# Optimization experiments

Hardware: AMD Instinct MI355X
Metric: run time of the kernel (lower is better)

Reference implementation:

```python
"""One inference step (DEPTH layers) of a hybrid causal decoder trunk serving a prompt group and a sample group.

Layer (pre-RMSNorm, plain residual adds):
  xn = rmsnorm(h)
  one combined input projection xn @ w_in -> [GLU pair for mixer A (2*C_A) | u,v for mixer B (2*C_B) | branch gates (2*D_MODEL)]
  mixer A (Conformer conv module): GLU -> causal depthwise conv (width 31) -> LayerNorm over channels -> swish -> pointwise C_A->D_MODEL
  mixer B (chunked gMLP spatial gating): gelu -> u, v halves; u * (W_s[h] LN(v) + b[h]) over 128-position chunks, W_s lower-triangular per head group; -> pointwise C_B->D_MODEL
  merge: sigmoid(gate_A) * y_A + sigmoid(gate_B) * y_B, then one output projection D_MODEL->D_MODEL
  h = h + merge
  channel mixer (ConvFFN): up-projection to [a | b] (2*D_FF), causal depthwise conv (width 3) on a, gelu(conv(a)) * b, down-projection
  h = h + ffn
Final RMSNorm.

Inputs:
  x_prompt        (BATCH, SEQ, D_MODEL)            positions 0..SEQ-1
  x_sample        (DEC_BATCH, DEC_SEQ, D_MODEL)    positions PAST_LEN..PAST_LEN+DEC_SEQ-1
  state_conv_a    (DEPTH, DEC_BATCH, CONV_A_W-1, C_A)   last 30 GLU rows (mixer A conv input)
  state_ffn_conv  (DEPTH, DEC_BATCH, CONV_F_W-1, D_FF)  last 2 up-projected gate rows (ConvFFN conv input)
  weights with leading DEPTH axis (final norm gain: (D_MODEL,))
Outputs (tuple):
  y_prompt              (BATCH, SEQ, D_MODEL)
  y_sample              (DEC_BATCH, DEC_SEQ, D_MODEL)
  new_conv_a_prompt     (DEPTH, BATCH, CONV_A_W-1, C_A)
  new_conv_a_sample     (DEPTH, DEC_BATCH, CONV_A_W-1, C_A)
  new_chunk_v_sample    (DEPTH, DEC_BATCH, DEC_SEQ, C_B)   normalised v rows of the chunk opened at PAST_LEN
  new_ffn_conv_prompt   (DEPTH, BATCH, CONV_F_W-1, D_FF)
  new_ffn_conv_sample   (DEPTH, DEC_BATCH, CONV_F_W-1, D_FF)
"""
import jax, jax.numpy as jnp
from jax import lax

D_MODEL = 1024
BATCH = 8
SEQ = 2048
DEPTH = 1
DEC_BATCH = 128
DEC_SEQ = 4

C_A = D_MODEL
C_B = D_MODEL
CONV_A_W = 31
CHUNK = 128
H_B = 8
HD_B = C_B // H_B
D_FF = ((8 * D_MODEL // 3 + 127) // 128) * 128
CONV_F_W = 3
EPS = 1e-6
N_IN = 2 * C_A + 2 * C_B + 2 * D_MODEL


def _rmsnorm(x, g):
    xf = x.astype(jnp.float32)
    y = xf * lax.rsqrt(jnp.mean(xf * xf, axis=-1, keepdims=True) + EPS)
    return (y * g.astype(jnp.float32)).astype(x.dtype)


def _layernorm(x, g, b):
    xf = x.astype(jnp.float32)
    mu = jnp.mean(xf, axis=-1, keepdims=True)
    xc = xf - mu
    var = jnp.mean(xc * xc, axis=-1, keepdims=True)
    y = xc * lax.rsqrt(var + EPS) * g.astype(jnp.float32) + b.astype(jnp.float32)
    return y.astype(x.dtype)


def _causal_dwconv(x_full, w, b):
    c = x_full.shape[-1]
    out = lax.conv_general_dilated(
        x_full, w[:, None, :].astype(x_full.dtype), window_strides=(1,), padding='VALID',
        dimension_numbers=('NWC', 'WIO', 'NWC'), feature_group_count=c)
    return out + b.astype(out.dtype)


def _chunk_spatial_mix(v, w_s, b_s):
    n, t, c = v.shape
    L = min(t, CHUNK)
    t_pad = -(-t // L) * L
    if t_pad != t:
        v = jnp.pad(v, ((0, 0), (0, t_pad - t), (0, 0)))
    nc = t_pad // L
    vh = v.reshape(n, nc, L, H_B, HD_B)
    mask = jnp.tril(jnp.ones((L, L), dtype=bool))
    w = jnp.where(mask[None], w_s[:, :L, :L], 0.0).astype(v.dtype)
    bias = jnp.transpose(b_s[:, :L])[None, None, :, :, None].astype(v.dtype)
    s = jnp.einsum('hts,ncshd->ncthd', w, vh) + bias
    return s.reshape(n, t_pad, c)[:, :t]


def _token_mixers(xn, conv_prev, w_in, dw_a, b_dw_a, ln_a_g, ln_a_b, w_a_out,
                  ln_b_g, ln_b_b, w_s, b_s, w_b_out, w_out):
    proj = xn @ w_in.astype(xn.dtype)
    pa, pb, pg = jnp.split(proj, [2 * C_A, 2 * C_A + 2 * C_B], axis=-1)
    a_val, a_gate = jnp.split(pa, 2, axis=-1)
    glu = a_val * jax.nn.sigmoid(a_gate)
    glu_full = jnp.concatenate([conv_prev.astype(glu.dtype), glu], axis=1)
    conv_new = glu_full[:, -(CONV_A_W - 1):]
    ca = _causal_dwconv(glu_full, dw_a, b_dw_a)
    y_a = jax.nn.silu(_layernorm(ca, ln_a_g, ln_a_b)) @ w_a_out.astype(xn.dtype)
    z = jax.nn.gelu(pb, approximate=False)
    u, v = jnp.split(z, 2, axis=-1)
    v_n = _layernorm(v, ln_b_g, ln_b_b)
    y_b = (u * _chunk_spatial_mix(v_n, w_s, b_s)) @ w_b_out.astype(xn.dtype)
    g_a, g_b = jnp.split(jax.nn.sigmoid(pg), 2, axis=-1)
    out = (g_a * y_a + g_b * y_b) @ w_out.astype(xn.dtype)
    return out, conv_new, v_n


def _conv_ffn(xn, ffn_prev, w_up, dw_f, b_dw_f, w_down):
    h = xn @ w_up.astype(xn.dtype)
    a, b = jnp.split(h, 2, axis=-1)
    a_full = jnp.concatenate([ffn_prev.astype(a.dtype), a], axis=1)
    ffn_new = a_full[:, -(CONV_F_W - 1):]
    ac = _causal_dwconv(a_full, dw_f, b_dw_f)
    return (jax.nn.gelu(ac, approximate=False) * b) @ w_down.astype(xn.dtype), ffn_new


def setup_inputs(seed: int = 0) -> dict:
    key = jax.random.key(seed)
    ks = jax.random.split(key, 24)
    f32 = jnp.float32
    nrm = lambda k, shape, s: jax.random.normal(k, shape, f32) * s
    return {
        "x_prompt": nrm(ks[0], (BATCH, SEQ, D_MODEL), 1.0),
        "x_sample": nrm(ks[1], (DEC_BATCH, DEC_SEQ, D_MODEL), 1.0),
        "state_conv_a": nrm(ks[2], (DEPTH, DEC_BATCH, CONV_A_W - 1, C_A), 0.5),
        "state_ffn_conv": nrm(ks[3], (DEPTH, DEC_BATCH, CONV_F_W - 1, D_FF), 1.0),
        "g_mix": 1.0 + nrm(ks[4], (DEPTH, D_MODEL), 0.02),
        "w_in": nrm(ks[5], (DEPTH, D_MODEL, N_IN), D_MODEL ** -0.5),
        "dw_a": nrm(ks[6], (DEPTH, CONV_A_W, C_A), CONV_A_W ** -0.5),
        "b_dw_a": nrm(ks[7], (DEPTH, C_A), 0.01),
        "ln_a_g": 1.0 + nrm(ks[8], (DEPTH, C_A), 0.02),
        "ln_a_b": nrm(ks[9], (DEPTH, C_A), 0.01),
        "w_a_out": nrm(ks[10], (DEPTH, C_A, D_MODEL), C_A ** -0.5),
        "ln_b_g": 1.0 + nrm(ks[11], (DEPTH, C_B), 0.02),
        "ln_b_b": nrm(ks[12], (DEPTH, C_B), 0.01),
        "w_s": nrm(ks[13], (DEPTH, H_B, CHUNK, CHUNK), CHUNK ** -0.5),
        "b_s": 1.0 + nrm(ks[14], (DEPTH, H_B, CHUNK), 0.01),
        "w_b_out": nrm(ks[15], (DEPTH, C_B, D_MODEL), C_B ** -0.5),
        "w_out": nrm(ks[16], (DEPTH, D_MODEL, D_MODEL), D_MODEL ** -0.5),
        "g_ffn": 1.0 + nrm(ks[17], (DEPTH, D_MODEL), 0.02),
        "w_up": nrm(ks[18], (DEPTH, D_MODEL, 2 * D_FF), D_MODEL ** -0.5),
        "dw_f": nrm(ks[19], (DEPTH, CONV_F_W, D_FF), CONV_F_W ** -0.5),
        "b_dw_f": nrm(ks[20], (DEPTH, D_FF), 0.01),
        "w_down": nrm(ks[21], (DEPTH, D_FF, D_MODEL), D_FF ** -0.5),
        "g_final": 1.0 + nrm(ks[22], (D_MODEL,), 0.02),
    }


def reference(x_prompt, x_sample, state_conv_a, state_ffn_conv, g_mix, w_in, dw_a, b_dw_a,
              ln_a_g, ln_a_b, w_a_out, ln_b_g, ln_b_b, w_s, b_s, w_b_out, w_out,
              g_ffn, w_up, dw_f, b_dw_f, w_down, g_final):
    hp, hs = x_prompt, x_sample
    nb = x_prompt.shape[0]
    conv_p_list, conv_s_list, v_s_list, ffn_p_list, ffn_s_list = [], [], [], [], []
    for l in range(DEPTH):
        mix_w = (w_in[l], dw_a[l], b_dw_a[l], ln_a_g[l], ln_a_b[l], w_a_out[l],
                 ln_b_g[l], ln_b_b[l], w_s[l], b_s[l], w_b_out[l], w_out[l])
        ffn_w = (w_up[l], dw_f[l], b_dw_f[l], w_down[l])
        zero_conv = jnp.zeros((nb, CONV_A_W - 1, C_A), hp.dtype)
        zero_ffn = jnp.zeros((nb, CONV_F_W - 1, D_FF), hp.dtype)
        mp, conv_p, _ = _token_mixers(_rmsnorm(hp, g_mix[l]), zero_conv, *mix_w)
        hp = hp + mp
        fp, ffn_p = _conv_ffn(_rmsnorm(hp, g_ffn[l]), zero_ffn, *ffn_w)
        hp = hp + fp
        ms, conv_s, v_s = _token_mixers(_rmsnorm(hs, g_mix[l]), state_conv_a[l], *mix_w)
        hs = hs + ms
        fs, ffn_s = _conv_ffn(_rmsnorm(hs, g_ffn[l]), state_ffn_conv[l], *ffn_w)
        hs = hs + fs
        conv_p_list.append(conv_p)
        conv_s_list.append(conv_s)
        v_s_list.append(v_s)
        ffn_p_list.append(ffn_p)
        ffn_s_list.append(ffn_s)
    y_prompt = _rmsnorm(hp, g_final)
    y_sample = _rmsnorm(hs, g_final)
    new_conv_a_prompt = jnp.stack(conv_p_list, axis=0)
    new_conv_a_sample = jnp.stack(conv_s_list, axis=0)
    new_chunk_v_sample = jnp.stack(v_s_list, axis=0)
    new_ffn_conv_prompt = jnp.stack(ffn_p_list, axis=0)
    new_ffn_conv_sample = jnp.stack(ffn_s_list, axis=0)
    return (y_prompt, y_sample, new_conv_a_prompt, new_conv_a_sample, new_chunk_v_sample,
            new_ffn_conv_prompt, new_ffn_conv_sample)
```

## Files before the change

kernel.hip:

```cpp
#include <hip/hip_runtime.h>
#include <hip/hip_cooperative_groups.h>
#include <cstdio>
#include <cstdint>
namespace cg = cooperative_groups;
namespace pg8 {
#define PG8_LAS __attribute__((address_space(3)))
typedef unsigned short bf16_t;
typedef short bf16x8 __attribute__((ext_vector_type(8)));
typedef float f32x4 __attribute__((ext_vector_type(4)));
typedef unsigned u32x4 __attribute__((ext_vector_type(4)));
constexpr int BM = 256, BK = 64, HALF = 128, HTB = HALF * BK * 2  , STAGE_BYTES = 8 * HTB, NXCD = 8, WGM = 8;

__host__ __device__ __forceinline__ int lds_byte(int r, int c) { const int st = (r >> 4) * 2 + (c >> 5), rr = r & 15, cc = c & 31, ob = rr * 64 + cc * 2; return st * 1024 + (ob ^ (((ob >> 9) & 1) << 5)); }
__host__ __device__ __forceinline__ void stage_rc(int b, int& R, int& C) { const int st = b / 1024, sb = b % 1024, swz = sb ^ (((sb >> 9) & 1) << 5); R = (st >> 1) * 16 + swz / 64; C = (st & 1) * 32 + (swz % 64) / 2; }
__host__ __device__ __forceinline__ int perm32(int rho) { const int n = rho >> 4, i = rho & 15; return 8 * (i >> 2) + 4 * n + (i & 3); }

struct Unit { int pm, pn; };
struct Gemm { const bf16_t* A; const bf16_t* Bt; int M, N, K, lda; };

struct StaticOrder {
    int nM, nN, nwg, G, c;
    __host__ __device__ void init(int M, int N, int G_, int c_) { nM = M / BM; nN = N / BM; nwg = nM * nN; G = G_; c = c_; }
    __host__ __device__ bool next(int i, Unit& u) const {
        const long L = (long)i * G + c; if (L >= nwg) return false;
// ... 228 lines not shown
            PG8_STAGE(PG8_SB(0, 1), b2 + hB, voffB);
            PG8_WAIT_V(6); PG8_BAR; PG8_MMA(1, 1, At, B1); PG8_BAR;
            PG8_LDB(B0, 1, 0); PG8_SCHED; PG8_LDA(At, 1, 0); PG8_STAGE(PG8_SA(0, 1), a2 + hA, voffA);
            PG8_WAIT_L(8); PG8_BAR; PG8_WAIT_L(0); PG8_MMA(0, 0, At, B0); PG8_BAR; PG8_SCHED;
            PG8_LDB(B1, 1, 1); PG8_STAGE(PG8_SB(1, 0), b3, voffB);
            PG8_BAR; PG8_WAIT_L(0); PG8_MMA(0, 1, At, B1); PG8_BAR;
            PG8_LDA(At, 1, 1); PG8_STAGE(PG8_SA(1, 0), a3, voffA);
            PG8_BAR; PG8_WAIT_L(0); PG8_MMA(1, 0, At, B0); PG8_BAR; PG8_SCHED;
            PG8_STAGE(PG8_SB(1, 1), b3 + hB, voffB);
            PG8_WAIT_V(6); PG8_BAR; PG8_MMA(1, 1, At, B1); PG8_BAR;
            }
        }
        if constexpr (ALIGN_EPI) { if (wr == 0) PG8_BAR; }
        if constexpr (!Epi::AFTER_DRAIN) { E(acc, cur, wr, wc, fr, fq); S.done(cur); }
        if (!has_next) break;
#pragma unroll
        for (int a = 0; a < 2; ++a)
#pragma unroll
            for (int b = 0; b < 2; ++b)
#pragma unroll
                for (int m = 0; m < 4; ++m)
#pragma unroll
                    for (int n = 0; n < 2; ++n) acc[a][b][m][n] = (f32x4){0.f, 0.f, 0.f, 0.f};
        cur = nxt; cA = nA; cB = nB; ++ui;
        if constexpr (ALIGN_EPI) { if (wr == 1) PG8_BAR; }
    }
    PG8_WAIT_V(0);
    if constexpr (!ALIGN_EPI) { if (wr == 0) PG8_BAR; }
    PG8_BAR;
    if constexpr (Epi::AFTER_DRAIN) { E.fused(acc, cur, wr, wc, fr, fq, lds, wid, lane); S.done(cur); }
#undef PG8_SA
#undef PG8_SB
#undef PG8_STAGE
#undef PG8_LDA
#undef PG8_LDB
#undef PG8_MMA
#undef PG8_WAIT_V
#undef PG8_WAIT_L
#undef PG8_BAR
#undef PG8_SCHED
}
}

constexpr int DM = 1024, NBP = 8, SEQ = 2048, NBS = 128, TS = 4, MP = NBP * SEQ, MS = NBS * TS, MT = MP + MS;
constexpr int NIN = 6144, DFF = 2816, NUP = 2 * DFF, CAW = 31, HB = 8;
constexpr float EPS = 1e-6f;
constexpr int NWAVES = 8, NTHR = 512;
constexpr size_t O_Y = 0, O_CAP = (size_t)MT * DM, O_CAS = O_CAP + (size_t)NBP * 30 * DM, O_VS = O_CAS + (size_t)NBS * 30 * DM, O_FP = O_VS + (size_t)MS * DM, O_FS = O_FP + (size_t)NBP * 2 * DFF, O_END = O_FS + (size_t)NBS * 2 * DFF;
constexpr size_t MiB = 1u << 20;
constexpr size_t WS_SS1 = 0, WS_SS2 = 128 * 1024, WS_BAR = 512 * 1024;
constexpr size_t WS_WUP = 1 * MiB, WS_WDN = 12 * MiB, WS_WIN = 18 * MiB, WS_WA = 30 * MiB, WS_WB = 32 * MiB, WS_WO = 34 * MiB;
constexpr size_t WS_XN = 36 * MiB;
constexpr size_t WS_GLU = 69 * MiB, WS_UV = 102 * MiB, WS_GG = 168 * MiB;
constexpr size_t WS_MG = WS_GLU;
constexpr size_t WS_ACT = WS_GLU;
constexpr size_t WS_SL = 192 * MiB, WS_SF = 200 * MiB;
constexpr size_t WS_END = WS_SF + (size_t)256 * 4 * DFF * 4;
static_assert(WS_ACT + (size_t)MT * DFF * 2 <= WS_SL && WS_SL + (size_t)256 * 2 * DFF * 4 <= WS_SF && WS_END <= 256 * MiB && WS_GG + (size_t)MT * 2048 * 2 <= 256 * MiB, "d_ws map");
constexpr int LDS_BYTES = 147456;

#define LAS __attribute__((address_space(3)))
typedef unsigned short bf16;
typedef unsigned v4u __attribute__((ext_vector_type(4)));
typedef unsigned v2u __attribute__((ext_vector_type(2)));
typedef float f32x4 __attribute__((ext_vector_type(4)));
typedef float f32x2 __attribute__((ext_vector_type(2)));
typedef short bf16x8 __attribute__((ext_vector_type(8)));
#define LDS_WAIT() asm volatile("s_waitcnt lgkmcnt(0)" ::: "memory")
__device__ __forceinline__ unsigned f2bf(float f) { unsigned u = __builtin_bit_cast(unsigned, f); return (u + 0x7fffu + ((u >> 16) & 1u)) >> 16; }
__device__ __forceinline__ unsigned pk2(float lo, float hi) { return f2bf(lo) | (f2bf(hi) << 16); }
__device__ __forceinline__ float blo(unsigned u) { return __uint_as_float(u << 16); }
__device__ __forceinline__ float bhi(unsigned u) { return __uint_as_float(u & 0xffff0000u); }
__device__ __forceinline__ float sigmf(float x) { return __builtin_amdgcn_rcpf(1.0f + __builtin_amdgcn_exp2f(x * -1.44269504089f)); }
__device__ __forceinline__ float wave_sum(float v) {
#pragma unroll
    for (int o = 1; o < 64; o <<= 1) v += __shfl_xor(v, o);
    return v;
}

struct Args { const float* in[23]; float* out; unsigned char* ws; };
struct Frame { LAS unsigned char* lds; int tid, lane, wave, vcu, G; };
__device__ __forceinline__ Frame phase_frame(const Frame& F0) { Frame F = F0; int t = F0.tid; asm volatile("" : "+v"(t)); F.tid = t; F.lane = t & 63; return F; }

#define XB_TMO      128
#define XB_XCNT(j)  (256  + 64 * (j))
#define XB_XSUB(j)  (1280 + 64 * (j))
#define XB_XGEN(j)  (2304 + 64 * (j))
#define XB_TOP      3328
#define XB_TOPGEN   3392
#define XCD_BAR_WORDS 3456
#define XB_SPIN_CAP (1u << 18)

__device__ __forceinline__ unsigned xb_ld(unsigned* p)              { return __hip_atomic_load(p, __ATOMIC_RELAXED, __HIP_MEMORY_SCOPE_AGENT); }
__device__ __forceinline__ unsigned xb_add(unsigned* p, unsigned v) { return __hip_atomic_fetch_add(p, v, __ATOMIC_RELAXED, __HIP_MEMORY_SCOPE_AGENT); }
__device__ __forceinline__ unsigned xb_xcc_id() { return (unsigned)__builtin_amdgcn_s_getreg((3 << 11) | 20) & 0xFu; }
#define XB_SPIN(cond, bar) do { unsigned _sp = 0; while (cond) { __builtin_amdgcn_s_sleep(1); \
    if ((++_sp & 255u) == 0u) { if (xb_ld(&(bar)[XB_TMO])) break; if (_sp > XB_SPIN_CAP) { atomicAdd(&(bar)[XB_TMO], 1u); break; } } } } while (0)

struct XcdBarrier {
    unsigned* bar; unsigned x;
    volatile LAS unsigned* st;
};

__device__ __forceinline__ XcdBarrier xcd_barrier_post(unsigned* bar, volatile LAS unsigned* st) {
    XcdBarrier b; b.bar = bar; b.x = xb_xcc_id(); b.st = st;
    if (threadIdx.x == 0) (void)xb_add(&bar[XB_XCNT(b.x)], 1u);
    return b;
}
__device__ __forceinline__ void xcd_barrier_complete(unsigned* bar, unsigned x, unsigned& nloc, unsigned& nx) {
    const unsigned G = gridDim.x * gridDim.y * gridDim.z;
    unsigned sum, cnt, mine, sp = 0u;
    for (;;) {
        sum = 0u; cnt = 0u; mine = 0u;
#pragma unroll
        for (unsigned j = 0; j < 16; ++j) { const unsigned c = xb_ld(&bar[XB_XCNT(j)]); sum += c; cnt += (c > 0u) ? 1u : 0u; mine = (j == x) ? c : mine; }
        if (sum == G) break;
        __builtin_amdgcn_s_sleep(1);
        if ((++sp & 255u) == 0u) { if (xb_ld(&bar[XB_TMO])) break; if (sp > XB_SPIN_CAP) { atomicAdd(&bar[XB_TMO], 1u); break; } }
    }
    nloc = mine > 0u ? mine : 1u; nx = cnt > 0u ? cnt : 1u;
}

__device__ __forceinline__ void xcd_barrier(const XcdBarrier& b) {
    asm volatile("s_waitcnt vmcnt(0)" ::: "memory");
    __syncthreads();
    if (threadIdx.x == 0) {
        unsigned* bar = b.bar;
        __builtin_amdgcn_s_waitcnt(0);
        unsigned nloc = b.st[0], nx = b.st[1];
        if (nloc == 0u) { xcd_barrier_complete(bar, b.x, nloc, nx); b.st[0] = nloc; b.st[1] = nx; }
        const unsigned old = xb_add(&bar[XB_XSUB(b.x)], 1u);
        const unsigned gen = old / nloc;
        if (old + 1u == (gen + 1u) * nloc) {
            __builtin_amdgcn_fence(__ATOMIC_RELEASE, "agent");
            asm volatile("s_waitcnt vmcnt(0)" ::: "memory");
            const unsigned og = xb_add(&bar[XB_TOP], 1u);
            const unsigned tg = og / nx;
            if (og + 1u == (tg + 1u) * nx) xb_add(&bar[XB_TOPGEN], 1u);
            else XB_SPIN(xb_ld(&bar[XB_TOPGEN]) == tg, bar);
            __builtin_amdgcn_fence(__ATOMIC_ACQUIRE, "agent");
            xb_add(&bar[XB_XGEN(b.x)], 1u);
            asm volatile("s_waitcnt vmcnt(0)" ::: "memory");
        } else {
            XB_SPIN(xb_ld(&bar[XB_XGEN(b.x)]) == gen, bar);
            __builtin_amdgcn_fence(__ATOMIC_ACQUIRE, "agent");
            asm volatile("s_waitcnt vmcnt(0)" ::: "memory");
        }
    }
    __syncthreads();
}

__device__ __forceinline__ void p0_transpose_item(const float* W, int K, int N, bf16* WT, int mode, const float* kscale, LAS float* scr, int item, int lane) {
    const int nblk = N / 32, kb = item / nblk, nb = item % nblk, k0 = 64 * kb, n0 = 32 * nb;
#pragma unroll 8
    for (int i = 0; i < 32; ++i) { const int kk = 2 * i + (lane >> 5); float v = W[(size_t)(k0 + kk) * N + n0 + (lane & 31)]; if (kscale) v *= kscale[k0 + kk]; scr[kk * 33 + (lane & 31)] = v; }
    LDS_WAIT(); asm volatile("" ::: "memory");
    int n0m = n0;
    if (mode == 1 && n0 < 2048) { const int half = n0 >= 1024 ? 1 : 0, ch = n0 - 1024 * half; n0m = 256 * (ch >> 7) + 128 * half + (ch & 127); }
    if (mode == 2) { const int half = n0 >= 2816 ? 1 : 0, ch = n0 - 2816 * half; n0m = 256 * (ch >> 7) + 128 * half + (ch & 127); }
    const int c = lane & 7;
#pragma unroll
    for (int j = 0; j < 4; ++j) { const int n = (lane >> 3) + 8 * j; const LAS float* s = scr + (8 * c) * 33 + n;
        v4u o; o.x = pk2(s[0 * 33], s[1 * 33]); o.y = pk2(s[2 * 33], s[3 * 33]); o.z = pk2(s[4 * 33], s[5 * 33]); o.w = pk2(s[6 * 33], s[7 * 33]);
        *(v4u*)(WT + (size_t)(n0m + n) * K + k0 + 8 * c) = o; }
    LDS_WAIT(); asm volatile("" ::: "memory");
}
__device__ __forceinline__ void rms_row_to_bf16(const float* xrow, const float* g, bf16* orow, int lane) {
    const f32x4* xr = (const f32x4*)xrow + lane; const f32x4* gr = (const f32x4*)g + lane;
    f32x4 v[4]; float s = 0.f;
#pragma unroll
    for (int j = 0; j < 4; ++j) { v[j] = xr[64 * j]; s += (v[j].x * v[j].x + v[j].y * v[j].y) + (v[j].z * v[j].z + v[j].w * v[j].w); }
    const float rstd = 1.0f / sqrtf(wave_sum(s) * (1.f / DM) + EPS);
    unsigned long long* o8 = (unsigned long long*)orow + lane;
#pragma unroll
    for (int j = 0; j < 4; ++j) { const f32x4 gg = gr[64 * j]; o8[64 * j] = (unsigned long long)pk2(v[j].x * rstd * gg.x, v[j].y * rstd * gg.y) | ((unsigned long long)pk2(v[j].z * rstd * gg.z, v[j].w * rstd * gg.w) << 32); }
}
__device__ __forceinline__ void p0_prologue(const Frame& F0, const Args& a) {
    const Frame F = phase_frame(F0);
    unsigned char* ws = a.ws;
    LAS float* scr = (LAS float*)(F.lds + F.wave * 16384);
    const int gw = F.vcu * NWAVES + F.wave, NGW = F.G * NWAVES;
    constexpr int I_IN = (DM / 64) * (NIN / 32), I_SQ = (DM / 64) * (DM / 32), I_UP = (DM / 64) * (NUP / 32), I_DN = (DFF / 64) * (DM / 32);
    constexpr int NITEMS = I_IN + 3 * I_SQ + I_UP + I_DN;
    for (int it = gw; it < NITEMS; it += NGW) {
        int r = it;
        if (r < I_IN) { p0_transpose_item(a.in[5], DM, NIN, (bf16*)(ws + WS_WIN), 1, nullptr, scr, r, F.lane); continue; } r -= I_IN;
        if (r < I_SQ) { p0_transpose_item(a.in[10], DM, DM, (bf16*)(ws + WS_WA), 0, nullptr, scr, r, F.lane); continue; } r -= I_SQ;
        if (r < I_SQ) { p0_transpose_item(a.in[15], DM, DM, (bf16*)(ws + WS_WB), 0, nullptr, scr, r, F.lane); continue; } r -= I_SQ;
        if (r < I_SQ) { p0_transpose_item(a.in[16], DM, DM, (bf16*)(ws + WS_WO), 0, nullptr, scr, r, F.lane); continue; } r -= I_SQ;
        if (r < I_UP) { p0_transpose_item(a.in[18], DM, NUP, (bf16*)(ws + WS_WUP), 2, a.in[17], scr, r, F.lane); continue; } r -= I_UP;
        p0_transpose_item(a.in[21], DFF, DM, (bf16*)(ws + WS_WDN), 0, nullptr, scr, r, F.lane);
    }
    bf16* XN = (bf16*)(ws + WS_XN);
    for (int m = gw; m < MT; m += NGW) {
        const float* xr = m < MP ? a.in[0] + (size_t)m * DM : a.in[1] + (size_t)(m - MP) * DM;
        rms_row_to_bf16(xr, a.in[4], XN + (size_t)m * DM, F.lane);
    }
    float* ss = (float*)(ws + WS_SS1);
    for (int i = F.vcu * NTHR + F.tid; i < (int)(2 * WS_SS2 / 4); i += F.G * NTHR) ss[i] = 0.f;

}

__device__ __forceinline__ void ln_silu_row(const LAS float* src, bf16* dst, const float* g, const float* bt, int lane) {
    f32x4 v[4]; float s = 0.f;
#pragma unroll
    for (int j = 0; j < 4; ++j) { v[j] = *(const LAS f32x4*)(src + 4 * lane + 256 * j); s += (v[j].x + v[j].y) + (v[j].z + v[j].w); }
    const float mean = wave_sum(s) * (1.f / DM); float s2 = 0.f;
#pragma unroll
    for (int j = 0; j < 4; ++j) { v[j] = v[j] - mean; s2 += (v[j].x * v[j].x + v[j].y * v[j].y) + (v[j].z * v[j].z + v[j].w * v[j].w); }
    const float rstd = 1.0f / sqrtf(wave_sum(s2) * (1.f / DM) + EPS);
#pragma unroll
    for (int j = 0; j < 4; ++j) { const f32x4 gg = *(const f32x4*)(g + 4 * lane + 256 * j), bb = *(const f32x4*)(bt + 4 * lane + 256 * j);
        f32x4 y = v[j] * rstd * gg + bb; y = (f32x4){y.x * sigmf(y.x), y.y * sigmf(y.y), y.z * sigmf(y.z), y.w * sigmf(y.w)};
        v2u w; w.x = pk2(y.x, y.y); w.y = pk2(y.z, y.w); *(v2u*)(dst + 4 * lane + 256 * j) = w; }
}
__device__ __forceinline__ void convA_prompt(const Frame& F0, const Args& a, const unsigned* G32, bf16* ACTA, size_t grow0, bool has_hist, float* capout) {
    const Frame F = phase_frame(F0);
    const int c0 = 2 * F.tid;
    LAS float* CB = (LAS float*)F.lds;
    const float* dw = a.in[6];
    f32x2 w[CAW];
#pragma unroll
    for (int k = 0; k < CAW; ++k) w[k] = *(const f32x2*)(dw + k * DM + c0);
    const f32x2 bias = *(const f32x2*)(a.in[7] + c0);
    f32x2 ring[32];
#pragma unroll
    for (int j = 0; j < 32; ++j) ring[j] = (f32x2){0.f, 0.f};
    if (has_hist) {
        const unsigned* hp = G32 + (grow0 - 30) * 512 + F.tid;
#pragma unroll
        for (int j = 0; j < 30; ++j) { const unsigned u = hp[(size_t)j * 512]; ring[2 + j] = (f32x2){blo(u), bhi(u)}; }
    }
    for (int base = 0; base < 64; base += 32) {
        const unsigned* gp = G32 + (grow0 + base) * 512 + F.tid;
#pragma unroll
        for (int jg = 0; jg < 32; jg += 8) {
            unsigned tmp[8];
#pragma unroll
            for (int jj = 0; jj < 8; ++jj) tmp[jj] = gp[(size_t)(jg + jj) * 512];
#pragma unroll
            for (int jj = 0; jj < 8; ++jj) {
                const int j = jg + jj;
                const f32x2 nv = (f32x2){blo(tmp[jj]), bhi(tmp[jj])};
                ring[j] = nv;
                f32x2 o = bias;
#pragma unroll
                for (int k = 0; k < CAW; ++k) o += ring[(j + k + 2) & 31] * w[k];
                *(LAS f32x2*)(CB + j * DM + c0) = o;
            }
            __builtin_amdgcn_sched_barrier(0);
        }
        if (capout && base == 32) {
#pragma unroll
            for (int j = 2; j < 32; ++j) *(f32x2*)(capout + (size_t)(j - 2) * DM + c0) = ring[j];
        }
        __syncthreads();
#pragma unroll 1
        for (int r = F.wave; r < 32; r += NWAVES) ln_silu_row(CB + r * DM, ACTA + (grow0 + base + r) * DM, a.in[8], a.in[9], F.lane);
        __syncthreads();
    }
}
__device__ __forceinline__ void convA_sample(const Frame& F0, const Args& a, const unsigned* G32, bf16* ACTA, int s, const float* hst, float* casout) {
    const Frame F = phase_frame(F0);
    const int c0 = 2 * F.tid;
    LAS float* CB = (LAS float*)F.lds;
    const float* dw = a.in[6];
    f32x2 w[CAW];
#pragma unroll
    for (int k = 0; k < CAW; ++k) w[k] = *(const f32x2*)(dw + k * DM + c0);
    const f32x2 bias = *(const f32x2*)(a.in[7] + c0);
    f32x2 o[4] = {bias, bias, bias, bias};
    const size_t grow0 = (size_t)MP + 4 * s;
#pragma unroll
    for (int i = 0; i < 34; ++i) {
        f32x2 x;
        if (i < 30) x = *(const f32x2*)(hst + i * DM + c0);
        else { const unsigned u = G32[(grow0 + (i - 30)) * 512 + F.tid]; x = (f32x2){blo(u), bhi(u)}; }
        if (i >= 4) *(f32x2*)(casout + (i - 4) * DM + c0) = x;
#pragma unroll
        for (int t = 0; t < 4; ++t) { const int k = i - t; if (k >= 0 && k < CAW) o[t] += x * w[k]; }
    }
#pragma unroll
    for (int t = 0; t < 4; ++t) *(LAS f32x2*)(CB + t * DM + c0) = o[t];
    __syncthreads();
    if (F.wave < 4) ln_silu_row(CB + F.wave * DM, ACTA + (grow0 + F.wave) * DM, a.in[8], a.in[9], F.lane);
    __syncthreads();
}

__device__ __forceinline__ void ln_stats16(const bf16* vrow, int lane, float (&x)[16], float& mean, float& rstd) {
    const v4u p = *(const v4u*)(vrow + 8 * lane), q = *(const v4u*)(vrow + 512 + 8 * lane);
    x[0] = blo(p.x); x[1] = bhi(p.x); x[2] = blo(p.y); x[3] = bhi(p.y); x[4] = blo(p.z); x[5] = bhi(p.z); x[6] = blo(p.w); x[7] = bhi(p.w);
    x[8] = blo(q.x); x[9] = bhi(q.x); x[10] = blo(q.y); x[11] = bhi(q.y); x[12] = blo(q.z); x[13] = bhi(q.z); x[14] = blo(q.w); x[15] = bhi(q.w);
    float s = 0.f;
#pragma unroll
    for (int i = 0; i < 16; ++i) s += x[i];
    mean = wave_sum(s) * (1.f / DM); float s2 = 0.f;
#pragma unroll
    for (int i = 0; i < 16; ++i) { const float d = x[i] - mean; s2 += d * d; }
    rstd = 1.0f / sqrtf(wave_sum(s2) * (1.f / DM) + EPS);
}
constexpr int VT_LD = 130, WT_LD = 136;
constexpr int MB_STAT = 0, MB_VT = 1024, MB_WT = MB_VT + 128 * VT_LD * 2 + 64;
static_assert(MB_WT % 16 == 0 && MB_WT + 128 * WT_LD * 2 <= 131072, "mixer-B LDS map");
__device__ __forceinline__ void mixB_prompt(const Frame& F0, const Args& a, bf16* UV, int ch, int hh) {
    const Frame F = phase_frame(F0);
    const size_t R0 = (size_t)ch * 128;
    LAS f32x2* STAT = (LAS f32x2*)(F.lds + MB_STAT);
    LAS unsigned char* VT = F.lds + MB_VT; LAS unsigned char* WT = F.lds + MB_WT;
    const float* lng = a.in[11]; const float* lnb = a.in[12]; const float* w_s = a.in[13]; const float* b_s = a.in[14];
    for (int i = 0; i < 16; ++i) { const int r = F.wave * 16 + i; float x[16], mean, rstd; ln_stats16(UV + (R0 + r) * 2048 + 1024, F.lane, x, mean, rstd); if (F.lane == 0) STAT[r] = (f32x2){mean, rstd}; }
    __syncthreads();
    const int lr = F.lane & 15, lq = F.lane >> 4;
    for (int hq = 0; hq < 4; ++hq) {
        const int h = hh * 4 + hq;
#pragma unroll
        for (int i = 0; i < 4; ++i) { const int idx = F.tid + NTHR * i, r = idx >> 4, cgp = idx & 15, c = h * 128 + cgp * 8;
            const v4u p = *(const v4u*)(UV + (R0 + r) * 2048 + 1024 + c); const f32x2 st = STAT[r];
            const f32x4 g0 = *(const f32x4*)(lng + c), g1 = *(const f32x4*)(lng + c + 4), b0 = *(const f32x4*)(lnb + c), b1 = *(const f32x4*)(lnb + c + 4);
            LAS unsigned* dst = (LAS unsigned*)(VT + (r * VT_LD + cgp * 8) * 2);
            dst[0] = pk2((blo(p.x) - st.x) * st.y * g0.x + b0.x, (bhi(p.x) - st.x) * st.y * g0.y + b0.y);
            dst[1] = pk2((blo(p.y) - st.x) * st.y * g0.z + b0.z, (bhi(p.y) - st.x) * st.y * g0.w + b0.w);
            dst[2] = pk2((blo(p.z) - st.x) * st.y * g1.x + b1.x, (bhi(p.z) - st.x) * st.y * g1.y + b1.y);
            dst[3] = pk2((blo(p.w) - st.x) * st.y * g1.z + b1.z, (bhi(p.w) - st.x) * st.y * g1.w + b1.w); }
#pragma unroll
        for (int i = 0; i < 8; ++i) { const int idx = F.tid + NTHR * i, t = idx >> 5, sg = idx & 31;
            const f32x4 wv = *(const f32x4*)(w_s + ((size_t)h * 128 + t) * 128 + sg * 4); const int s0 = sg * 4;
            v2u o; o.x = pk2(s0 <= t ? wv.x : 0.f, s0 + 1 <= t ? wv.y : 0.f); o.y = pk2(s0 + 2 <= t ? wv.z : 0.f, s0 + 3 <= t ? wv.w : 0.f);
            *(LAS v2u*)(WT + (t * WT_LD + s0) * 2) = o; }
        __syncthreads();
        bf16x8 af[4];
#pragma unroll
        for (int ks = 0; ks < 4; ++ks) {
#pragma unroll
            for (int kk = 0; kk < 8; ++kk) af[ks][kk] = (short)*(const LAS unsigned short*)(VT + ((32 * ks + 8 * lq + kk) * VT_LD + 16 * F.wave + lr) * 2);
        }
#pragma unroll
        for (int tb = 0; tb < 8; ++tb) {
            f32x4 acc = (f32x4){0.f, 0.f, 0.f, 0.f};
#pragma unroll
            for (int ks = 0; ks < 4; ++ks) {
                if (32 * ks <= 16 * tb + 15) {
                    const bf16x8 bfr = *(const LAS bf16x8*)(WT + ((16 * tb + lr) * WT_LD + 32 * ks + 8 * lq) * 2);
                    acc = __builtin_amdgcn_mfma_f32_16x16x32_bf16(af[ks], bfr, acc, 0, 0, 0);
                }
            }
            const int t = 16 * tb + lr, c = h * 128 + 16 * F.wave + 4 * lq;
            bf16* up = UV + (R0 + t) * 2048 + c;
            const v2u uu = *(const v2u*)up; const float bsv = b_s[h * 128 + t];
            v2u o; o.x = pk2(blo(uu.x) * (acc[0] + bsv), bhi(uu.x) * (acc[1] + bsv)); o.y = pk2(blo(uu.y) * (acc[2] + bsv), bhi(uu.y) * (acc[3] + bsv));
            *(v2u*)up = o;
        }
        __syncthreads();
    }
}
__device__ __forceinline__ void mixB_sample(const Frame& F0, const Args& a, bf16* UV, int s, float* out_vs) {
    const Frame F = phase_frame(F0);
    LAS float* SV = (LAS float*)F.lds;
    const float* lng = a.in[11]; const float* lnb = a.in[12]; const float* w_s = a.in[13]; const float* b_s = a.in[14];
    const size_t R0 = (size_t)MP + 4 * s;
    if (F.wave < 4) {
        const int t = F.wave; float x[16], mean, rstd; ln_stats16(UV + (R0 + t) * 2048 + 1024, F.lane, x, mean, rstd);
#pragma unroll
        for (int hf = 0; hf < 2; ++hf) { const int c = 512 * hf + 8 * F.lane;
#pragma unroll
            for (int q = 0; q < 2; ++q) { const f32x4 g = *(const f32x4*)(lng + c + 4 * q), b = *(const f32x4*)(lnb + c + 4 * q);
                const f32x4 xv = (f32x4){x[8 * hf + 4 * q], x[8 * hf + 4 * q + 1], x[8 * hf + 4 * q + 2], x[8 * hf + 4 * q + 3]};
                const f32x4 y = (xv - mean) * rstd * g + b;
                *(f32x4*)(out_vs + ((size_t)4 * s + t) * DM + c + 4 * q) = y; *(LAS f32x4*)(SV + t * DM + c + 4 * q) = y; } }
    }
    __syncthreads();
    const int c0 = 2 * F.tid, h = c0 >> 7;
#pragma unroll
    for (int t = 0; t < 4; ++t) {
        const float bsv = b_s[h * 128 + t]; float s0 = bsv, s1 = bsv;
#pragma unroll
        for (int sp = 0; sp <= t; ++sp) { const float wv = w_s[((size_t)h * 128 + t) * 128 + sp]; const f32x2 vv = *(const LAS f32x2*)(SV + sp * DM + c0); s0 += wv * vv.x; s1 += wv * vv.y; }
        unsigned* up = (unsigned*)(UV + (R0 + t) * 2048 + c0); const unsigned uu = *up;
        *up = pk2(blo(uu) * s0, bhi(uu) * s1);
    }
    __syncthreads();
}

__device__ __forceinline__ void ld8f(const float* p, float (&x)[8]) { const f32x4 a = *(const f32x4*)p, b = *(const f32x4*)(p + 4); x[0] = a.x; x[1] = a.y; x[2] = a.z; x[3] = a.w; x[4] = b.x; x[5] = b.y; x[6] = b.z; x[7] = b.w; }
__device__ __forceinline__ void st8f(float* p, const float (&x)[8]) { *(f32x4*)p = (f32x4){x[0], x[1], x[2], x[3]}; *(f32x4*)(p + 4) = (f32x4){x[4], x[5], x[6], x[7]}; }
__device__ __forceinline__ void p6_fixup(const Frame& F0, const Args& a, float* out) {
    const Frame F = phase_frame(F0);
    bf16* ACT = (bf16*)(a.ws + WS_ACT); const float* SL = (const float*)(a.ws + WS_SL); const float* SF = (const float*)(a.ws + WS_SF);
    constexpr int NG = DFF / 8, NIT = 256 * 2 * NG;
    const float* dwf = a.in[19]; const float* bdw = a.in[20];
    for (int it = F.vcu * NTHR + F.tid; it < NIT; it += F.G * NTHR) {
        const int bi = it / NG, cgp = it - bi * NG, c = cgp * 8, blk = bi >> 1, i = bi & 1;
        if ((blk & 31) != 0) {
            float l0[8], l1[8], f0[8], f1[8], fb[8], w0[8], w1[8], w2[8], bs[8];
            ld8f(SL + ((size_t)(blk - 1) * 2 + 0) * DFF + c, l0); ld8f(SL + ((size_t)(blk - 1) * 2 + 1) * DFF + c, l1);
            ld8f(SF + ((size_t)(blk * 2 + 0) * 2 + 0) * DFF + c, f0); ld8f(SF + ((size_t)(blk * 2 + 1) * 2 + 0) * DFF + c, f1); ld8f(SF + ((size_t)(blk * 2 + i) * 2 + 1) * DFF + c, fb);
            ld8f(dwf + c, w0); ld8f(dwf + DFF + c, w1); ld8f(dwf + 2 * DFF + c, w2); ld8f(bdw + c, bs);
            float o[8];
#pragma unroll
            for (int j = 0; j < 8; j += 2) {
                const float x2a = i == 0 ? l0[j] : l1[j], x1a = i == 0 ? l1[j] : f0[j], x0a = i == 0 ? f0[j] : f1[j];
                const float x2b = i == 0 ? l0[j + 1] : l1[j + 1], x1b = i == 0 ? l1[j + 1] : f0[j + 1], x0b = i == 0 ? f0[j + 1] : f1[j + 1];
                f32x2 cv = (f32x2){x2a * w0[j] + x1a * w1[j] + x0a * w2[j] + bs[j], x2b * w0[j + 1] + x1b * w1[j + 1] + x0b * w2[j + 1] + bs[j + 1]};
                cv = pg8::gelu_pk(cv); o[j] = cv.x * fb[j]; o[j + 1] = cv.y * fb[j + 1]; }
            v4u w; w.x = pk2(o[0], o[1]); w.y = pk2(o[2], o[3]); w.z = pk2(o[4], o[5]); w.w = pk2(o[6], o[7]);
            *(v4u*)(ACT + ((size_t)blk * 64 + i) * DFF + c) = w;
        }
        if ((blk & 31) == 31) { float l[8]; ld8f(SL + ((size_t)blk * 2 + i) * DFF + c, l); st8f(out + O_FP + ((size_t)(blk >> 5) * 2 + i) * DFF + c, l); }
    }
}

struct SmallSrc { const bf16* A; int lda; const bf16* Bt; };
template <int NSRC, class Epi>
__device__ __forceinline__ void small_gemm(const Frame& F0, const SmallSrc (&src)[NSRC], int K, int N, const Epi& E) {
    const Frame F = phase_frame(F0);
    const int fr = F.lane & 15, fq = F.lane >> 4;
    const int ntn = N / 16, ntiles = (MS / 16) * ntn;
    for (int tile = F.vcu * NWAVES + F.wave; tile < ntiles; tile += F.G * NWAVES) {
        const int tm = tile / ntn, tn = tile - tm * ntn;
        f32x4 acc[NSRC];
#pragma unroll
        for (int sidx = 0; sidx < NSRC; ++sidx) {
            const bf16* ap = src[sidx].A + (size_t)(16 * tm + fr) * src[sidx].lda + 8 * fq;
            const bf16* bp = src[sidx].Bt + (size_t)(16 * tn + fr) * K + 8 * fq;
            f32x4 c = (f32x4){0.f, 0.f, 0.f, 0.f};
#pragma unroll 1
            for (int k = 0; k < K; k += 256) {
                bf16x8 af[8], bfm[8];
#pragma unroll
                for (int i = 0; i < 8; ++i) { af[i] = *(const bf16x8*)(ap + k + 32 * i); bfm[i] = *(const bf16x8*)(bp + k + 32 * i); }
#pragma unroll
                for (int i = 0; i < 8; ++i) c = __builtin_amdgcn_mfma_f32_16x16x32_bf16(bfm[i], af[i], c, 0, 0, 0);
            }
            acc[sidx] = c;
        }
        E(acc, 16 * tm + fr, 16 * tn + 4 * fq, fq);
    }
}
struct SEpiMerge {
    bf16* MG; const bf16* GG;
    __device__ __forceinline__ void operator()(const f32x4 (&acc)[2], int r, int c, int fq) const {
        const size_t row = (size_t)MP + r;
        const v2u ga = *(const v2u*)(GG + row * 2048 + c), gb = *(const v2u*)(GG + row * 2048 + 1024 + c);
        v2u o; o.x = pk2(blo(ga.x) * acc[0][0] + blo(gb.x) * acc[1][0], bhi(ga.x) * acc[0][1] + bhi(gb.x) * acc[1][1]);
        o.y = pk2(blo(ga.y) * acc[0][2] + blo(gb.y) * acc[1][2], bhi(ga.y) * acc[0][3] + bhi(gb.y) * acc[1][3]);
        *(v2u*)(MG + row * DM + c) = o;
    }
};
template <bool RB16> struct SEpiRes {
    const float* R; const bf16* RB; float* Y; bf16* YB; float* ss;
    __device__ __forceinline__ void operator()(const f32x4 (&acc)[1], int r, int c, int fq) const {
        const size_t off = (size_t)r * DM + c;
        f32x4 h;
        if (RB16) { const v2u p = *(const v2u*)(RB + off); h = (f32x4){blo(p.x), bhi(p.x), blo(p.y), bhi(p.y)} + acc[0]; *(f32x4*)(Y + off) = h; }
        else { h = *(const f32x4*)(R + off) + acc[0]; v2u w; w.x = pk2(h[0], h[1]); w.y = pk2(h[2], h[3]); *(v2u*)(YB + off) = w; }
        float sq = (h[0] * h[0] + h[1] * h[1]) + (h[2] * h[2] + h[3] * h[3]);
        sq += __shfl_xor(sq, 16); sq += __shfl_xor(sq, 32);
        if (fq == 0) atomicAdd(ss + r, sq);
    }
};

__global__ void __launch_bounds__(NTHR, 2) fwd_mega(Args a) {
    extern __shared__ __attribute__((aligned(16))) unsigned char lds_raw[];
    cg::grid_group grid = cg::this_grid();
    Frame F; F.lds = (LAS unsigned char*)lds_raw; F.tid = threadIdx.x; F.lane = F.tid & 63; F.wave = __builtin_amdgcn_readfirstlane(F.tid >> 6);
    F.G = gridDim.x; { const int bx = blockIdx.x; F.vcu = (F.G % 8 == 0) ? (bx % 8) * (F.G / 8) + bx / 8 : bx; }
    unsigned char* ws = a.ws; float* out = a.out;
    volatile LAS unsigned* bst = (volatile LAS unsigned*)(F.lds + 131072 + 64);
    if (F.tid < 2) bst[F.tid] = 0u;
    __syncthreads();
    bf16* XN = (bf16*)(ws + WS_XN); bf16* GLU = (bf16*)(ws + WS_GLU); bf16* UV = (bf16*)(ws + WS_UV); bf16* GG = (bf16*)(ws + WS_GG);
    bf16* MG = (bf16*)(ws + WS_MG); bf16* ACT = (bf16*)(ws + WS_ACT); bf16* ACTA = (bf16*)(out + O_Y);
    float* ss1 = (float*)(ws + WS_SS1); float* ss2 = (float*)(ws + WS_SS2);

    const XcdBarrier bar = xcd_barrier_post((unsigned*)(ws + WS_BAR), bst);
    if (a.ws == nullptr) grid.sync();
    p0_prologue(F, a);
    xcd_barrier(bar);
    { pg8::Gemm g{XN, (const bf16*)(ws + WS_WIN), MT, NIN, DM, DM}; pg8::StaticOrder S; S.init(MT, NIN, F.G, (int)blockIdx.x);
      pg8::EpiG1 E{GLU, UV, GG};
      pg8::gemm_phase<pg8::EpiG1, pg8::StaticOrder, true, true>(F.lds, g, S, E); }
    xcd_barrier(bar);
    for (int u = F.vcu; u < 256; u += F.G) {
        mixB_prompt(F, a, UV, u >> 1, u & 1);
        { const int b = u >> 5, t0 = (u & 31) * 64; const bool last = (u & 31) == 31;
          convA_prompt(F, a, (const unsigned*)GLU, ACTA, (size_t)b * SEQ + t0, t0 > 0, last ? out + O_CAP + (size_t)b * 30 * DM : nullptr); }
        if (u < 128) convA_sample(F, a, (const unsigned*)GLU, ACTA, u, a.in[2] + (size_t)u * 30 * DM, out + O_CAS + (size_t)u * 30 * DM);
        else mixB_sample(F, a, UV, u - 128, out + O_VS);
    }
    xcd_barrier(bar);
    { const SmallSrc src[2] = {{ACTA + (size_t)MP * DM, DM, (const bf16*)(ws + WS_WA)}, {UV + (size_t)MP * 2048, 2048, (const bf16*)(ws + WS_WB)}};
      SEpiMerge E{MG, GG}; small_gemm<2, SEpiMerge>(F, src, DM, DM, E); }
    { pg8::Gemm g{ACTA, (const bf16*)(ws + WS_WA), MP, DM, DM, DM}; pg8::StaticOrder S; S.init(MP, DM, F.G, (int)blockIdx.x);
      pg8::EpiMerge<0> E{MG, GG};
      pg8::gemm_phase<pg8::EpiMerge<0>, pg8::StaticOrder, true, true>(F.lds, g, S, E); }
    { pg8::Gemm g{UV, (const bf16*)(ws + WS_WB), MP, DM, DM, 2048}; pg8::StaticOrder S; S.init(MP, DM, F.G, (int)blockIdx.x);
      pg8::EpiMerge<1> E{MG, GG};
      pg8::gemm_phase<pg8::EpiMerge<1>, pg8::StaticOrder, true, true>(F.lds, g, S, E); }
    xcd_barrier(bar);
    { const SmallSrc src[1] = {{MG + (size_t)MP * DM, DM, (const bf16*)(ws + WS_WO)}};
      SEpiRes<false> E{a.in[1], nullptr, nullptr, XN + (size_t)MP * DM, ss1 + MP}; small_gemm<1, SEpiRes<false>>(F, src, DM, DM, E); }
    { pg8::Gemm g{MG, (const bf16*)(ws + WS_WO), MP, DM, DM, DM}; pg8::StaticOrder S; S.init(MP, DM, F.G, (int)blockIdx.x);
      pg8::EpiRes<false> E{a.in[0], nullptr, nullptr, XN, ss1};
      pg8::gemm_phase<pg8::EpiRes<false>, pg8::StaticOrder, true, true>(F.lds, g, S, E); }
    xcd_barrier(bar);
    { pg8::Gemm g{XN, (const bf16*)(ws + WS_WUP), MT, NUP, DM, DM}; pg8::StaticOrder S; S.init(MT, NUP, F.G, (int)blockIdx.x);
      pg8::EpiUpFused E{ACT, ss1, a.in[19], a.in[20], a.in[3], (float*)(ws + WS_SL), (float*)(ws + WS_SF), out + O_FS};
      pg8::gemm_phase<pg8::EpiUpFused, pg8::StaticOrder, true, true>(F.lds, g, S, E); }
    xcd_barrier(bar);
    p6_fixup(F, a, out);
    xcd_barrier(bar);
    { const SmallSrc src[1] = {{ACT + (size_t)MP * DFF, DFF, (const bf16*)(ws + WS_WDN)}};
      SEpiRes<true> E{nullptr, XN + (size_t)MP * DM, out + O_Y + (size_t)MP * DM, nullptr, ss2 + MP}; small_gemm<1, SEpiRes<true>>(F, src, DFF, DM, E); }
    { pg8::Gemm g{ACT, (const bf16*)(ws + WS_WDN), MP, DM, DFF, DFF}; pg8::StaticOrder S; S.init(MP, DM, F.G, (int)blockIdx.x);
      pg8::EpiRes<true> E{nullptr, XN, out + O_Y, nullptr, ss2};
      pg8::gemm_phase<pg8::EpiRes<true>, pg8::StaticOrder, true, true>(F.lds, g, S, E); }
    xcd_barrier(bar);
    { const Frame F8 = phase_frame(F); const float* gf = a.in[22];
      for (int m = F8.vcu * NWAVES + F8.wave; m < MT; m += F.G * NWAVES) {
          f32x4* yr = (f32x4*)(out + O_Y + (size_t)m * DM) + F8.lane; const f32x4* gr = (const f32x4*)gf + F8.lane;
          const float rstd = 1.0f / sqrtf(ss2[m] * (1.f / DM) + EPS);
#pragma unroll
          for (int j = 0; j < 4; ++j) yr[64 * j] = yr[64 * j] * rstd * gr[64 * j]; } }
}

extern "C" void kernel_launch(void* const* d_in, const int* in_sizes, int n_in, void* d_out, int out_size, void* d_ws, size_t ws_size, hipStream_t stream) {
    static int grid = 0;
    if (grid == 0) {
        if (n_in != 23 || (size_t)out_size != O_END || ws_size < WS_END) { fprintf(stderr, "kernel_launch: unexpected shapes: n_in %d out %d ws %zu\n", n_in, out_size, ws_size); grid = -1; return; }
        int dev = 0, cus = 0, per_cu = 0;
        if (hipGetDevice(&dev) != hipSuccess || hipDeviceGetAttribute(&cus, hipDeviceAttributeMultiprocessorCount, dev) != hipSuccess) { grid = -1; return; }
        if (hipFuncSetAttribute((const void*)fwd_mega, hipFuncAttributeMaxDynamicSharedMemorySize, LDS_BYTES) != hipSuccess) { fprintf(stderr, "kernel_launch: hipFuncSetAttribute failed\n"); grid = -1; return; }
        if (hipOccupancyMaxActiveBlocksPerMultiprocessor(&per_cu, (const void*)fwd_mega, NTHR, LDS_BYTES) != hipSuccess || per_cu < 1) { fprintf(stderr, "kernel_launch: occupancy query says %d\n", per_cu); per_cu = 1; }
        (void)hipGetLastError();
        grid = cus * 1;
        fprintf(stderr, "kernel_launch: cus %d per_cu %d grid %d\n", cus, per_cu, grid);
    }
    if (grid < 0) return;
    if (hipMemsetAsync((char*)d_ws + WS_BAR, 0, XCD_BAR_WORDS * 4, stream) != hipSuccess) { fprintf(stderr, "kernel_launch: memset failed\n"); return; }
    Args a{};
    for (int i = 0; i < 23; ++i) a.in[i] = (const float*)d_in[i];
    a.out = (float*)d_out; a.ws = (unsigned char*)d_ws;
    void* args[] = {&a};
    hipError_t e = hipLaunchCooperativeKernel((const void*)fwd_mega, dim3(grid), dim3(NTHR), args, LDS_BYTES, stream);
    if (e != hipSuccess) fprintf(stderr, "kernel_launch: cooperative launch failed: %s (grid %d)\n", hipGetErrorString(e), grid);
}
```

Baseline: 970.5 us.

## Defer non-input weight transposes into the input-GEMM tail and batch loads

The prologue now transposes only the input-projection weights before the first barrier. The remaining weight transposes (mixer, output, FFN up/down) move after the input GEMM and are assigned to blocks that have no extra GEMM tile in the last round, filling idle tail time. The transpose loads are gathered into a register array before the LDS stores, and the RMSNorm prologue handles two rows per wave to raise memory-level parallelism. This adds register pressure and relies on the tail-imbalance calculation matching the GEMM schedule.

```diff
diff --git a/kernel.hip b/kernel.hip
--- a/kernel.hip
+++ b/kernel.hip
@@ -404,8 +404,16 @@
 
 __device__ __forceinline__ void p0_transpose_item(const float* W, int K, int N, bf16* WT, int mode, const float* kscale, LAS float* scr, int item, int lane) {
     const int nblk = N / 32, kb = item / nblk, nb = item % nblk, k0 = 64 * kb, n0 = 32 * nb;
-#pragma unroll 8
-    for (int i = 0; i < 32; ++i) { const int kk = 2 * i + (lane >> 5); float v = W[(size_t)(k0 + kk) * N + n0 + (lane & 31)]; if (kscale) v *= kscale[k0 + kk]; scr[kk * 33 + (lane & 31)] = v; }
+    float tv[32];
+    const float* wp = W + (size_t)(k0 + (lane >> 5)) * N + n0 + (lane & 31);
+#pragma unroll
+    for (int i = 0; i < 32; ++i) tv[i] = wp[(size_t)(2 * i) * N];
+    if (kscale) {
+#pragma unroll
+        for (int i = 0; i < 32; ++i) tv[i] *= kscale[k0 + 2 * i + (lane >> 5)];
+    }
+#pragma unroll
+    for (int i = 0; i < 32; ++i) scr[(2 * i + (lane >> 5)) * 33 + (lane & 31)] = tv[i];
     LDS_WAIT(); asm volatile("" ::: "memory");
     int n0m = n0;
     if (mode == 1 && n0 < 2048) { const int half = n0 >= 1024 ? 1 : 0, ch = n0 - 1024 * half; n0m = 256 * (ch >> 7) + 128 * half + (ch & 127); }
@@ -427,14 +435,12 @@
 #pragma unroll
     for (int j = 0; j < 4; ++j) { const f32x4 gg = gr[64 * j]; o8[64 * j] = (unsigned long long)pk2(v[j].x * rstd * gg.x, v[j].y * rstd * gg.y) | ((unsigned long long)pk2(v[j].z * rstd * gg.z, v[j].w * rstd * gg.w) << 32); }
 }
-__device__ __forceinline__ void p0_prologue(const Frame& F0, const Args& a) {
+constexpr int I_IN = (DM / 64) * (NIN / 32), I_SQ = (DM / 64) * (DM / 32), I_UP = (DM / 64) * (NUP / 32), I_DN = (DFF / 64) * (DM / 32), NITEMS = I_IN + 3 * I_SQ + I_UP + I_DN;
+__device__ __forceinline__ void p0_weights(const Frame& F0, const Args& a, int it_lo, int it_hi, int widx, int wcnt) {
     const Frame F = phase_frame(F0);
     unsigned char* ws = a.ws;
     LAS float* scr = (LAS float*)(F.lds + F.wave * 16384);
-    const int gw = F.vcu * NWAVES + F.wave, NGW = F.G * NWAVES;
-    constexpr int I_IN = (DM / 64) * (NIN / 32), I_SQ = (DM / 64) * (DM / 32), I_UP = (DM / 64) * (NUP / 32), I_DN = (DFF / 64) * (DM / 32);
-    constexpr int NITEMS = I_IN + 3 * I_SQ + I_UP + I_DN;
-    for (int it = gw; it < NITEMS; it += NGW) {
+    for (int it = it_lo + widx; it < it_hi; it += wcnt) {
         int r = it;
         if (r < I_IN) { p0_transpose_item(a.in[5], DM, NIN, (bf16*)(ws + WS_WIN), 1, nullptr, scr, r, F.lane); continue; } r -= I_IN;
         if (r < I_SQ) { p0_transpose_item(a.in[10], DM, DM, (bf16*)(ws + WS_WA), 0, nullptr, scr, r, F.lane); continue; } r -= I_SQ;
@@ -443,14 +449,33 @@
         if (r < I_UP) { p0_transpose_item(a.in[18], DM, NUP, (bf16*)(ws + WS_WUP), 2, a.in[17], scr, r, F.lane); continue; } r -= I_UP;
         p0_transpose_item(a.in[21], DFF, DM, (bf16*)(ws + WS_WDN), 0, nullptr, scr, r, F.lane);
     }
+}
+__device__ __forceinline__ void p0_rows(const Frame& F0, const Args& a) {
+    const Frame F = phase_frame(F0);
+    unsigned char* ws = a.ws;
+    const int gw = F.vcu * NWAVES + F.wave, NGW = F.G * NWAVES;
     bf16* XN = (bf16*)(ws + WS_XN);
-    for (int m = gw; m < MT; m += NGW) {
-        const float* xr = m < MP ? a.in[0] + (size_t)m * DM : a.in[1] + (size_t)(m - MP) * DM;
-        rms_row_to_bf16(xr, a.in[4], XN + (size_t)m * DM, F.lane);
+    for (int m = gw; m < MT; m += 2 * NGW) {
+        const int m2 = m + NGW; const bool has2 = m2 < MT; const int mb = has2 ? m2 : m;
+        const float* xa = m < MP ? a.in[0] + (size_t)m * DM : a.in[1] + (size_t)(m - MP) * DM;
+        const float* xb = mb < MP ? a.in[0] + (size_t)mb * DM : a.in[1] + (size_t)(mb - MP) * DM;
+        const f32x4* pa = (const f32x4*)xa + F.lane; const f32x4* pb = (const f32x4*)xb + F.lane; const f32x4* gr = (const f32x4*)a.in[4] + F.lane;
+        f32x4 va[4], vb[4]; float sa = 0.f, sb = 0.f;
+#pragma unroll
+        for (int j = 0; j < 4; ++j) { va[j] = pa[64 * j]; vb[j] = pb[64 * j]; }
+#pragma unroll
+        for (int j = 0; j < 4; ++j) { sa += (va[j].x * va[j].x + va[j].y * va[j].y) + (va[j].z * va[j].z + va[j].w * va[j].w); sb += (vb[j].x * vb[j].x + vb[j].y * vb[j].y) + (vb[j].z * vb[j].z + vb[j].w * vb[j].w); }
+#pragma unroll
+        for (int o = 1; o < 64; o <<= 1) { sa += __shfl_xor(sa, o); sb += __shfl_xor(sb, o); }
+        const float ra = 1.0f / sqrtf(sa * (1.f / DM) + EPS), rb = 1.0f / sqrtf(sb * (1.f / DM) + EPS);
+        unsigned long long* oa = (unsigned long long*)(XN + (size_t)m * DM) + F.lane; unsigned long long* ob = (unsigned long long*)(XN + (size_t)mb * DM) + F.lane;
+#pragma unroll
+        for (int j = 0; j < 4; ++j) { const f32x4 gg = gr[64 * j];
+            oa[64 * j] = (unsigned long long)pk2(va[j].x * ra * gg.x, va[j].y * ra * gg.y) | ((unsigned long long)pk2(va[j].z * ra * gg.z, va[j].w * ra * gg.w) << 32);
+            if (has2) ob[64 * j] = (unsigned long long)pk2(vb[j].x * rb * gg.x, vb[j].y * rb * gg.y) | ((unsigned long long)pk2(vb[j].z * rb * gg.z, vb[j].w * rb * gg.w) << 32); }
     }
     float* ss = (float*)(ws + WS_SS1);
     for (int i = F.vcu * NTHR + F.tid; i < (int)(2 * WS_SS2 / 4); i += F.G * NTHR) ss[i] = 0.f;
-
 }
 
 __device__ __forceinline__ void ln_silu_row(const LAS float* src, bf16* dst, const float* g, const float* bt, int lane) {
@@ -726,11 +751,15 @@
 
     const XcdBarrier bar = xcd_barrier_post((unsigned*)(ws + WS_BAR), bst);
     if (a.ws == nullptr) grid.sync();
-    p0_prologue(F, a);
+    p0_weights(F, a, 0, I_IN, F.vcu * NWAVES + F.wave, F.G * NWAVES);
+    p0_rows(F, a);
     xcd_barrier(bar);
     { pg8::Gemm g{XN, (const bf16*)(ws + WS_WIN), MT, NIN, DM, DM}; pg8::StaticOrder S; S.init(MT, NIN, F.G, (int)blockIdx.x);
       pg8::EpiG1 E{GLU, UV, GG};
-      pg8::gemm_phase<pg8::EpiG1, pg8::StaticOrder, true, true>(F.lds, g, S, E); }
+      pg8::gemm_phase<pg8::EpiG1, pg8::StaticOrder, true, true>(F.lds, g, S, E);
+      const int nu = (MT / 256) * (NIN / 256), extra = nu % F.G;
+      if (extra == 0) p0_weights(F, a, I_IN, NITEMS, (int)blockIdx.x * NWAVES + F.wave, F.G * NWAVES);
+      else if ((int)blockIdx.x >= extra) p0_weights(F, a, I_IN, NITEMS, ((int)blockIdx.x - extra) * NWAVES + F.wave, (F.G - extra) * NWAVES); }
     xcd_barrier(bar);
     for (int u = F.vcu; u < 256; u += F.G) {
         mixB_prompt(F, a, UV, u >> 1, u & 1);
```

Result: faster. 932.3 us (-3.9%).
